# Performance work log

Hardware: AMD Instinct MI355X
Metric: run time of the kernel (lower is better)

The kernel has to match this reference:

```python
"""Hybrid interleaved decoder trunk: short gated convolution layers alternating with
LongNet-style dilated sliding-window attention layers, each followed by a dense SwiGLU FFN.

Inputs:
  x            (BATCH, SEQ, D_MODEL)           residual stream
  mix_norm     (DEPTH, D_MODEL)                RMSNorm gain before each token mixer
  ffn_norm     (DEPTH, D_MODEL)                RMSNorm gain before each FFN
  final_norm   (D_MODEL,)                      final RMSNorm gain
  conv_w_in    (N_CONV, D_MODEL, 3*D_MODEL)    combined projection -> [B gate | C gate | value]
  conv_kernel  (N_CONV, CONV_WIDTH, D_MODEL)   depthwise causal conv taps
  conv_w_out   (N_CONV, D_MODEL, D_MODEL)
  attn_w_qkv   (N_ATTN, D_MODEL, 3*D_MODEL)    single combined q/k/v projection (16 heads x 64)
  attn_w_out   (N_ATTN, D_MODEL, D_MODEL)
  rel_bias     (NUM_BUCKETS, N_HEADS)          T5 relative-position bias, shared by all layers
  ffn_w_gate   (DEPTH, D_MODEL, D_FF)
  ffn_w_up     (DEPTH, D_MODEL, D_FF)
  ffn_w_down   (DEPTH, D_FF, D_MODEL)
Output: (BATCH, SEQ, D_MODEL)
Layer i uses mixer (i mod 2): 0 -> short gated conv, 1 -> dilated attention.
"""
import math
import jax, jax.numpy as jnp
from jax import lax

D_MODEL = 1024
BATCH = 8
SEQ = 2048
DEPTH = 4

N_MIXERS = 2
N_HEADS = 16
HEAD_DIM = D_MODEL // N_HEADS
CONV_WIDTH = 3
BRANCHES = ((128, 1), (512, 4), (2048, 16))
NUM_BUCKETS = 32
MAX_DISTANCE = 2048
D_FF = ((8 * D_MODEL // 3 + 255) // 256) * 256
EPS = 1e-6
NEG_INF = -1e30


def rms_norm(x, g):
    xf = x.astype(jnp.float32)
    y = xf * lax.rsqrt(jnp.mean(xf * xf, axis=-1, keepdims=True) + EPS)
    return (y * g.astype(jnp.float32)).astype(x.dtype)


def t5_bucket(dist):
    """Causal T5 bucketing of non-negative distances into NUM_BUCKETS log-spaced buckets."""
    exact = NUM_BUCKETS // 2
    df = jnp.maximum(dist, 1).astype(jnp.float32)
    large = exact + (jnp.log(df / exact) / math.log(MAX_DISTANCE / exact)
                     * (NUM_BUCKETS - exact)).astype(jnp.int32)
    large = jnp.minimum(large, NUM_BUCKETS - 1)
    return jnp.where(dist < exact, dist, large)


def short_conv_mixer(h, w_in, conv_k, w_out):
    b, c, u = jnp.split(h @ w_in, 3, axis=-1)
    y = lax.conv_general_dilated(
        c * u, conv_k[:, None, :].astype(u.dtype),
        window_strides=(1,), padding=[(CONV_WIDTH - 1, 0)],
        dimension_numbers=("NWC", "WIO", "NWC"),
        feature_group_count=D_MODEL)
    return (b * y) @ w_out


def dilated_branch(q, k, v, rel_bias, window, dilation):
    """Query t attends to keys t - j*dilation, j = 0..window//dilation (causal).
    Keys are gathered by stride: positions are regrouped by residue mod dilation, which
    turns the pattern into a banded causal window over each strided subsequence.
    Returns normalised output (B,S,H,Dh) and log-denominator (B,S,H) in float32."""
    bsz, seq, nh, dh = q.shape
    blk = window // dilation
    L = seq // dilation
    nb = -(-L // blk)
    Lp = nb * blk

    def sub(t):
        t = t.reshape(bsz, L, dilation, nh, dh).transpose(0, 2, 1, 3, 4)
        t = jnp.pad(t, ((0, 0), (0, 0), (0, Lp - L), (0, 0), (0, 0)))
        return t.reshape(bsz, dilation, nb, blk, nh, dh)

    def with_prev(t):
        prev = jnp.pad(t, ((0, 0), (0, 0), (1, 0), (0, 0), (0, 0), (0, 0)))[:, :, :-1]
        return jnp.concatenate([prev, t], axis=3)

    qb = sub(q)
    kk = with_prev(sub(k))
    vv = with_prev(sub(v))

    s = jnp.einsum("brnqhd,brnkhd->brnhqk", qb, kk,
                   preferred_element_type=jnp.float32) * (HEAD_DIM ** -0.5)
    qi = jnp.arange(blk)[:, None]
    ki = jnp.arange(2 * blk)[None, :]
    rel = qi + blk - ki
    band = (rel >= 0) & (rel <= blk)
    valid_start = (jnp.arange(nb)[:, None, None] > 0) | (ki >= blk)[None]
    mask = band[None] & valid_start
    bias = rel_bias[t5_bucket(jnp.clip(rel, 0) * dilation)]
    s = s + bias.transpose(2, 0, 1).astype(jnp.float32)
    s = jnp.where(mask[:, None], s, NEG_INF)
    lse = jax.nn.logsumexp(s, axis=-1)
    p = jnp.exp(s - lse[..., None])
    o = jnp.einsum("brnhqk,brnkhd->brnqhd", p.astype(v.dtype), vv,
                   preferred_element_type=jnp.float32)

    o = o.reshape(bsz, dilation, Lp, nh, dh)[:, :, :L]
    o = o.transpose(0, 2, 1, 3, 4).reshape(bsz, seq, nh, dh)
    lse = lse.transpose(0, 1, 2, 4, 3).reshape(bsz, dilation, Lp, nh)[:, :, :L]
    lse = lse.transpose(0, 2, 1, 3).reshape(bsz, seq, nh)
    return o, lse


def dilated_attention_mixer(h, w_qkv, w_out, rel_bias):
    bsz, seq, _ = h.shape
    qkv = (h @ w_qkv).reshape(bsz, seq, 3, N_HEADS, HEAD_DIM)
    q, k, v = qkv[:, :, 0], qkv[:, :, 1], qkv[:, :, 2]
    outs, lses = [], []
    for window, dilation in BRANCHES:
        o, l = dilated_branch(q, k, v, rel_bias, window, dilation)
        outs.append(o)
        lses.append(l)
    alpha = jax.nn.softmax(jnp.stack(lses, axis=0), axis=0)
    o = jnp.sum(alpha[..., None] * jnp.stack(outs, axis=0), axis=0)
    return o.reshape(bsz, seq, D_MODEL).astype(h.dtype) @ w_out


def swiglu(h, w_gate, w_up, w_down):
    return (jax.nn.silu(h @ w_gate) * (h @ w_up)) @ w_down


def setup_inputs(seed: int = 0) -> dict:
    key = jax.random.key(seed)
    ks = jax.random.split(key, 14)
    n_conv = (DEPTH + 1) // 2
    n_attn = DEPTH // 2
    f32 = jnp.float32
    nrm = lambda k, shape, scale: jax.random.normal(k, shape, f32) * scale
    return {
        "x": nrm(ks[0], (BATCH, SEQ, D_MODEL), 1.0),
        "mix_norm": 1.0 + nrm(ks[1], (DEPTH, D_MODEL), 0.05),
        "ffn_norm": 1.0 + nrm(ks[2], (DEPTH, D_MODEL), 0.05),
        "final_norm": 1.0 + nrm(ks[3], (D_MODEL,), 0.05),
        "conv_w_in": nrm(ks[4], (n_conv, D_MODEL, 3 * D_MODEL), D_MODEL ** -0.5),
        "conv_kernel": nrm(ks[5], (n_conv, CONV_WIDTH, D_MODEL), CONV_WIDTH ** -0.5),
        "conv_w_out": nrm(ks[6], (n_conv, D_MODEL, D_MODEL), D_MODEL ** -0.5),
        "attn_w_qkv": nrm(ks[7], (n_attn, D_MODEL, 3 * D_MODEL), D_MODEL ** -0.5),
        "attn_w_out": nrm(ks[8], (n_attn, D_MODEL, D_MODEL), D_MODEL ** -0.5),
        "rel_bias": nrm(ks[9], (NUM_BUCKETS, N_HEADS), 0.2),
        "ffn_w_gate": nrm(ks[10], (DEPTH, D_MODEL, D_FF), D_MODEL ** -0.5),
        "ffn_w_up": nrm(ks[11], (DEPTH, D_MODEL, D_FF), D_MODEL ** -0.5),
        "ffn_w_down": nrm(ks[12], (DEPTH, D_FF, D_MODEL), D_FF ** -0.5),
    }


def reference(x, mix_norm, ffn_norm, final_norm, conv_w_in, conv_kernel, conv_w_out,
              attn_w_qkv, attn_w_out, rel_bias, ffn_w_gate, ffn_w_up, ffn_w_down):
    for i in range(DEPTH):
        h = rms_norm(x, mix_norm[i])
        j = i // N_MIXERS
        if i % N_MIXERS == 0:
            x = x + short_conv_mixer(h, conv_w_in[j], conv_kernel[j], conv_w_out[j])
        else:
            x = x + dilated_attention_mixer(h, attn_w_qkv[j], attn_w_out[j], rel_bias)
        h = rms_norm(x, ffn_norm[i])
        x = x + swiglu(h, ffn_w_gate[i], ffn_w_up[i], ffn_w_down[i])
    return rms_norm(x, final_norm)
```

## Files before the change

kernel.hip:

```cpp
#include <hip/hip_runtime.h>
#include <cstdio>
#include <cstdint>
namespace pg8 {
#define PG8_LAS __attribute__((address_space(3)))
typedef unsigned short bf16_t;
typedef short bf16x8 __attribute__((ext_vector_type(8)));
typedef float f32x4 __attribute__((ext_vector_type(4)));
typedef unsigned u32x4 __attribute__((ext_vector_type(4)));
constexpr int BM = 256, BK = 64, HALF = 128, HTB = HALF * BK * 2  , STAGE_BYTES = 8 * HTB, NXCD = 8, WGM = 4;

__host__ __device__ __forceinline__ int lds_byte(int r, int c) { const int st = (r >> 4) * 2 + (c >> 5), rr = r & 15, cc = c & 31, ob = rr * 64 + cc * 2; return st * 1024 + (ob ^ (((ob >> 9) & 1) << 5)); }
__host__ __device__ __forceinline__ void stage_rc(int b, int& R, int& C) { const int st = b / 1024, sb = b % 1024, swz = sb ^ (((sb >> 9) & 1) << 5); R = (st >> 1) * 16 + swz / 64; C = (st & 1) * 32 + (swz % 64) / 2; }
__host__ __device__ __forceinline__ int perm32(int rho) { const int n = rho >> 4, i = rho & 15; return 8 * (i >> 2) + 4 * n + (i & 3); }

struct Unit { int pm, pn, ord; };
struct Gemm { const bf16_t* A; const bf16_t* Bt; int M, N, K; };

struct StaticOrder {
    int nM, nN, nwg, G, c;
    __host__ __device__ void init(int M, int N, int G_, int c_) { nM = M / BM; nN = N / BM; nwg = nM * nN; G = G_; c = c_; }
    __host__ __device__ bool next(int i, Unit& u) const {
        const long L = (long)i * G + c; if (L >= nwg) return false;
        int wgid = (int)L; { const int q = nwg / NXCD, r = nwg % NXCD, xcd = wgid % NXCD, off = wgid / NXCD; wgid = (xcd < r ? xcd * (q + 1) : r * (q + 1) + (xcd - r) * q) + off; }
        const int nig = WGM * nN, gid = wgid / nig, fm = gid * WGM, gsz = (nM - fm) < WGM ? (nM - fm) : WGM;
// ... 5 lines not shown
};

constexpr int MROWS = 16384;
#ifndef USE_F16
#define USE_F16 0
#endif
typedef _Float16 h16x2 __attribute__((ext_vector_type(2))); typedef _Float16 h16x8 __attribute__((ext_vector_type(8))); typedef float f32x2c __attribute__((ext_vector_type(2)));
#if USE_F16
__device__ __forceinline__ unsigned cvt_pk_bf16(float lo, float hi) { const f32x2c v = {lo, hi}; return __builtin_bit_cast(unsigned, __builtin_convertvector(v, h16x2)); }
#define PG8_MFMA16(a, b, c) __builtin_amdgcn_mfma_f32_16x16x32_f16(__builtin_bit_cast(pg8::h16x8, (a)), __builtin_bit_cast(pg8::h16x8, (b)), (c), 0, 0, 0)
#else
typedef __bf16 bf16x2c __attribute__((ext_vector_type(2)));
__device__ __forceinline__ unsigned cvt_pk_bf16(float lo, float hi) { const f32x2c v = {lo, hi}; return __builtin_bit_cast(unsigned, __builtin_convertvector(v, bf16x2c)); }
#define PG8_MFMA16(a, b, c) __builtin_amdgcn_mfma_f32_16x16x32_bf16((a), (b), (c), 0, 0, 0)
#endif
__device__ __forceinline__ u32x4 pack8(const f32x4 v0, const f32x4 v1) { u32x4 w; w.x = cvt_pk_bf16(v0[0], v0[1]); w.y = cvt_pk_bf16(v0[2], v0[3]); w.z = cvt_pk_bf16(v1[0], v1[1]); w.w = cvt_pk_bf16(v1[2], v1[3]); return w; }
__device__ __forceinline__ float row_rstd(const float* ssq, int row) {
    const float s = (ssq[row] + ssq[MROWS + row]) + (ssq[2 * MROWS + row] + ssq[3 * MROWS + row]);
    return __builtin_amdgcn_rsqf(s * (1.0f / 1024.0f) + 1e-6f);
}
#define XPOSE_SETUP(stg_, wr_, wc_, fr_, fq_) const int xp_lane = (fq_) * 16 + (fr_), xp_tr = xp_lane >> 2, xp_tc = xp_lane & 3; PG8_LAS unsigned char* const xp_sl = (stg_) + ((wr_) * 4 + (wc_)) * 2048; \
    const int xp_wo = (fr_) * 64 + (((fq_) ^ ((fr_) >> 2)) << 4), xp_ro = xp_tr * 64 + ((xp_tc ^ (xp_tr >> 2)) << 4)
__device__ __forceinline__ u32x4 xpose_turn(PG8_LAS unsigned char* slot, int wo, int ro, const u32x4 v) { *(PG8_LAS u32x4*)(slot + wo) = v; return *(const PG8_LAS u32x4*)(slot + ro); }
#define XPOSE_TURN(slot_, v_) xpose_turn(xp_sl + (slot_) * 1024, xp_wo, xp_ro, (v_))
struct EpiQKV {
    static constexpr bool PERM = true, AFTER_DRAIN = false;
    bf16_t* O; const PG8_LAS float* rs; float c2; PG8_LAS unsigned char* stg;
    __device__ __forceinline__ void operator()(const f32x4 (&acc)[2][2][4][2], const Unit& u, int wr, int wc, int fr, int fq) const {
        XPOSE_SETUP(stg, wr, wc, fr, fq);
        const int row0 = u.pm * BM + wr * 64 + xp_tr, col0 = u.pn * BM + wc * 32 + 8 * xp_tc;
        const float sc = (u.pn < 4) ? c2 : 1.0f;
#pragma unroll
        for (int ai = 0; ai < 2; ++ai)
#pragma unroll
            for (int m = 0; m < 4; ++m) { const int row = row0 + ai * HALF + m * 16; const float rs = this->rs[u.ord * BM + ai * HALF + wr * 64 + m * 16 + fr] * sc; bf16_t* rowp = O + (size_t)row * 3072 + col0;
#pragma unroll
                for (int bj = 0; bj < 2; ++bj) *(u32x4*)(rowp + bj * HALF) = XPOSE_TURN(bj, pack8(acc[ai][bj][m][0] * rs, acc[ai][bj][m][1] * rs)); }
    }
};
struct EpiConvIn {
    static constexpr bool PERM = true, AFTER_DRAIN = false;
    bf16_t* Bo; bf16_t* CU; const PG8_LAS float* rs; PG8_LAS unsigned char* stg;
    __device__ __forceinline__ void operator()(const f32x4 (&acc)[2][2][4][2], const Unit& u, int wr, int wc, int fr, int fq) const {
        XPOSE_SETUP(stg, wr, wc, fr, fq);
        const int row0 = u.pm * BM + wr * 64 + xp_tr;
        if (u.pn < 4) {
            const int col0 = u.pn * BM + wc * 32 + 8 * xp_tc;
#pragma unroll
            for (int ai = 0; ai < 2; ++ai)
#pragma unroll
                for (int m = 0; m < 4; ++m) { const int row = row0 + ai * HALF + m * 16; const float rs = this->rs[u.ord * BM + ai * HALF + wr * 64 + m * 16 + fr]; bf16_t* rowp = Bo + (size_t)row * 1024 + col0;
#pragma unroll
                    for (int bj = 0; bj < 2; ++bj) *(u32x4*)(rowp + bj * HALF) = XPOSE_TURN(bj, pack8(acc[ai][bj][m][0] * rs, acc[ai][bj][m][1] * rs)); }
        } else {
            const int col0 = (u.pn - 4) * HALF + wc * 32 + 8 * xp_tc;
#pragma unroll
            for (int ai = 0; ai < 2; ++ai)
#pragma unroll
                for (int m = 0; m < 4; ++m) { const int row = row0 + ai * HALF + m * 16; const float rs = this->rs[u.ord * BM + ai * HALF + wr * 64 + m * 16 + fr]; const float rs2 = rs * rs;
                    *(u32x4*)(CU + (size_t)row * 1024 + col0) = XPOSE_TURN(m & 1, pack8(acc[ai][0][m][0] * acc[ai][1][m][0] * rs2, acc[ai][0][m][1] * acc[ai][1][m][1] * rs2)); }
        }
    }
};
__device__ __forceinline__ f32x4 swiglu4(const f32x4 g, const f32x4 u, float rs) {
    const f32x4 gk = g * (rs * -1.4426950408889634f);
    f32x4 t; t[0] = __builtin_amdgcn_exp2f(gk[0]); t[1] = __builtin_amdgcn_exp2f(gk[1]); t[2] = __builtin_amdgcn_exp2f(gk[2]); t[3] = __builtin_amdgcn_exp2f(gk[3]);
    const f32x4 d = t + 1.0f;
    f32x4 r; r[0] = __builtin_amdgcn_rcpf(d[0]); r[1] = __builtin_amdgcn_rcpf(d[1]); r[2] = __builtin_amdgcn_rcpf(d[2]); r[3] = __builtin_amdgcn_rcpf(d[3]);
    return (g * u) * (r * (rs * rs));
}
struct EpiSwiGLU {
    static constexpr bool PERM = true, AFTER_DRAIN = false;
    bf16_t* Hd; const PG8_LAS float* rs; PG8_LAS unsigned char* stg;
    __device__ __forceinline__ void operator()(const f32x4 (&acc)[2][2][4][2], const Unit& u, int wr, int wc, int fr, int fq) const {
        XPOSE_SETUP(stg, wr, wc, fr, fq);
        const int row0 = u.pm * BM + wr * 64 + xp_tr, col0 = u.pn * HALF + wc * 32 + 8 * xp_tc;
#pragma unroll
        for (int ai = 0; ai < 2; ++ai)
#pragma unroll
            for (int m = 0; m < 4; ++m) { const int row = row0 + ai * HALF + m * 16; const float rs = this->rs[u.ord * BM + ai * HALF + wr * 64 + m * 16 + fr];
                *(u32x4*)(Hd + (size_t)row * 2816 + col0) = XPOSE_TURN(m & 1, pack8(swiglu4(acc[ai][0][m][0], acc[ai][1][m][0], rs), swiglu4(acc[ai][0][m][1], acc[ai][1][m][1], rs))); }
    }
};
__device__ __forceinline__ void unpack8f(const u32x4 w, f32x4& a, f32x4& b) {
#if USE_F16
    const unsigned w0 = w.x, w1 = w.y, w2 = w.z, w3 = w.w;
    const f32x2c p0 = __builtin_convertvector(__builtin_bit_cast(h16x2, w0), f32x2c), p1 = __builtin_convertvector(__builtin_bit_cast(h16x2, w1), f32x2c);
    const f32x2c p2 = __builtin_convertvector(__builtin_bit_cast(h16x2, w2), f32x2c), p3 = __builtin_convertvector(__builtin_bit_cast(h16x2, w3), f32x2c);
    a[0] = p0.x; a[1] = p0.y; a[2] = p1.x; a[3] = p1.y; b[0] = p2.x; b[1] = p2.y; b[2] = p3.x; b[3] = p3.y;
#else
    a[0] = __builtin_bit_cast(float, w.x << 16); a[1] = __builtin_bit_cast(float, w.x & 0xffff0000u); a[2] = __builtin_bit_cast(float, w.y << 16); a[3] = __builtin_bit_cast(float, w.y & 0xffff0000u);
    b[0] = __builtin_bit_cast(float, w.z << 16); b[1] = __builtin_bit_cast(float, w.z & 0xffff0000u); b[2] = __builtin_bit_cast(float, w.w << 16); b[3] = __builtin_bit_cast(float, w.w & 0xffff0000u);
#endif
}
struct EpiRes {
    static constexpr bool PERM = true, AFTER_DRAIN = true;
    bf16_t* xb; float* ssq;
    __device__ __forceinline__ void fused(f32x4 (&acc)[2][2][4][2], const Unit& u, int wr, int wc, int fr, int fq, PG8_LAS unsigned char* lds, int wid, int lane) const {
        PG8_LAS float* P = (PG8_LAS float*)lds;
        const int col0 = u.pn * BM + wc * 32 + 8 * fq;
        u32x4 xr[2][4][2];
#pragma unroll
        for (int ai = 0; ai < 2; ++ai)
#pragma unroll
            for (int m = 0; m < 4; ++m) { const size_t off = (size_t)(u.pm * BM + ai * HALF + wr * 64 + m * 16 + fr) * 1024 + col0;
#pragma unroll
                for (int bj = 0; bj < 2; ++bj) xr[ai][m][bj] = *(const u32x4*)(xb + off + bj * HALF); }
#pragma unroll
        for (int ai = 0; ai < 2; ++ai)
#pragma unroll
            for (int m = 0; m < 4; ++m) { const int rl = ai * HALF + wr * 64 + m * 16 + fr; const size_t off = (size_t)(u.pm * BM + rl) * 1024 + col0; float s = 0.f;
#pragma unroll
                for (int bj = 0; bj < 2; ++bj) { f32x4 x0, x1; unpack8f(xr[ai][m][bj], x0, x1);
                    const f32x4 v0 = acc[ai][bj][m][0] + x0, v1 = acc[ai][bj][m][1] + x1;
                    *(u32x4*)(xb + off + bj * HALF) = pack8(v0, v1);
                    s += (v0[0] * v0[0] + v0[1] * v0[1]) + (v0[2] * v0[2] + v0[3] * v0[3]) + (v1[0] * v1[0] + v1[1] * v1[1]) + (v1[2] * v1[2] + v1[3] * v1[3]); }
                s += __shfl_xor(s, 16); s += __shfl_xor(s, 32);
                if (fq == 0) P[rl * 4 + wc] = s; }
        asm volatile("s_waitcnt lgkmcnt(0)" ::: "memory"); __builtin_amdgcn_s_barrier(); asm volatile("" ::: "memory");
        const int t = wid * 64 + lane;
        if (t < 256) { const f32x4 p = *(const PG8_LAS f32x4*)(P + t * 4); ssq[(size_t)u.pn * MROWS + u.pm * BM + t] = (p[0] + p[1]) + (p[2] + p[3]); }
    }
};

template <class Epi, class Sched, bool ALIGN_EPI = false, bool SP2 = false>
__device__ __forceinline__ void gemm_phase(PG8_LAS unsigned char* lds, const Gemm g, const Sched& S, const Epi& E) {
    const int tid = threadIdx.x, wid = __builtin_amdgcn_readfirstlane(tid >> 6), lane = tid & 63, wr = wid >> 2, wc = wid & 3, fr = lane & 15, fq = lane >> 4;
    const int K = g.K, nt = K / BK;
    unsigned voffA[2], voffB[2];
#pragma unroll
    for (int i = 0; i < 2; ++i) { int R, C; stage_rc(tid * 16 + i * 8192, R, C); const int Rb = Epi::PERM ? ((R & ~31) + perm32(R & 31)) : R;
        voffA[i] = (unsigned)(R * K + C) * 2u; voffB[i] = (unsigned)(Rb * K + C) * 2u; }
    const size_t kstep = (size_t)(BK * 2);
    const size_t hstep = (size_t)HALF * K * 2;
    const size_t tstep = 2 * hstep;
    const unsigned ldsw = (unsigned)wid * 1024u;
    const int aoff = lds_byte(wr * 64 + fr, fq * 8), boff = lds_byte(wc * 32 + fr, fq * 8);
#define PG8_SA(b, h) (((b) * 2 + (h)) * HTB)
#define PG8_SB(b, h) ((4 + (b) * 2 + (h)) * HTB)
#define PG8_STAGE(bufoff, gbase, voff) do { _Pragma("unroll") for (int _i = 0; _i < 2; ++_i) \
        __builtin_amdgcn_global_load_lds((const unsigned*)((const char*)(gbase) + (voff)[_i]), (PG8_LAS unsigned*)(lds + (bufoff) + ldsw + _i * 8192), 16, 0, 0); } while (0)
#define PG8_LDA(dst, b, h) do { _Pragma("unroll") for (int m = 0; m < 4; ++m) _Pragma("unroll") for (int k = 0; k < 2; ++k) dst[m][k] = *(const PG8_LAS bf16x8*)(lds + PG8_SA(b, h) + aoff + m * 2048 + k * 1024); } while (0)
#define PG8_LDB(dst, b, h) do { _Pragma("unroll") for (int n = 0; n < 2; ++n) _Pragma("unroll") for (int k = 0; k < 2; ++k) dst[n][k] = *(const PG8_LAS bf16x8*)(lds + PG8_SB(b, h) + boff + n * 2048 + k * 1024); } while (0)
#define PG8_MMA(ai, bj, At, Bt) do { __builtin_amdgcn_s_setprio(1); _Pragma("unroll") for (int m = 0; m < 4; ++m) _Pragma("unroll") for (int n = 0; n < 2; ++n) _Pragma("unroll") for (int k = 0; k < 2; ++k) \
        acc[ai][bj][m][n] = PG8_MFMA16(Bt[n][k], At[m][k], acc[ai][bj][m][n]); __builtin_amdgcn_s_setprio(0); } while (0)
#define PG8_WAIT_V(n) asm volatile("s_waitcnt vmcnt(" #n ")" ::: "memory")
#define PG8_WAIT_L(n) asm volatile("s_waitcnt lgkmcnt(" #n ")" ::: "memory")
#define PG8_BAR __builtin_amdgcn_s_barrier()
#define PG8_SCHED __builtin_amdgcn_sched_barrier(0)
    Unit cur, nxt; int ui = 0;
    if (!S.next(0, cur)) return;
    f32x4 acc[2][2][4][2];
#pragma unroll
    for (int a = 0; a < 2; ++a)
#pragma unroll
        for (int b = 0; b < 2; ++b)
#pragma unroll
            for (int m = 0; m < 4; ++m)
#pragma unroll
                for (int n = 0; n < 2; ++n) acc[a][b][m][n] = (f32x4){0.f, 0.f, 0.f, 0.f};
    bf16x8 At[4][2], B0[2][2], B1[2][2];
    const char* cA = (const char*)g.A + (size_t)cur.pm * tstep; const char* cB = (const char*)g.Bt + (size_t)cur.pn * tstep;
    S.a_ready(cur);
    if constexpr (SP2) {
        PG8_STAGE(PG8_SB(0, 0), cB, voffB); PG8_STAGE(PG8_SB(0, 1), cB + hstep, voffB); PG8_STAGE(PG8_SA(0, 0), cA, voffA); PG8_STAGE(PG8_SA(0, 1), cA + hstep, voffA);
        S.after_first_stage();
        if (wr == 1) PG8_BAR;
        PG8_WAIT_V(2); PG8_BAR;
        PG8_STAGE(PG8_SB(1, 0), cB + kstep, voffB); PG8_STAGE(PG8_SA(1, 0), cA + kstep, voffA); PG8_STAGE(PG8_SB(1, 1), cB + hstep + kstep, voffB);
        PG8_WAIT_V(6); PG8_BAR;
    } else {
        PG8_STAGE(PG8_SB(0, 0), cB, voffB); PG8_STAGE(PG8_SA(0, 0), cA, voffA); PG8_STAGE(PG8_SB(0, 1), cB + hstep, voffB); PG8_STAGE(PG8_SA(0, 1), cA + hstep, voffA);
        if (wr == 1) PG8_BAR;
        PG8_WAIT_V(4); PG8_BAR;
        PG8_STAGE(PG8_SB(1, 0), cB + kstep, voffB); PG8_STAGE(PG8_SA(1, 0), cA + kstep, voffA); PG8_STAGE(PG8_SB(1, 1), cB + hstep + kstep, voffB);
        PG8_WAIT_V(6); PG8_BAR;
    }
    for (;;) {
        const bool has_next = S.next(ui + 1, nxt);
        const char* nA = has_next ? (const char*)g.A + (size_t)nxt.pm * tstep : cA; const char* nB = has_next ? (const char*)g.Bt + (size_t)nxt.pn * tstep : cB;
        for (int t = 0; t < nt; t += 2) {
            const bool last = (t == nt - 2);
            const char* a1 = cA + (size_t)(t + 1) * kstep;
            const char* a2 = last ? nA : cA + (size_t)(t + 2) * kstep; const char* b2 = last ? nB : cB + (size_t)(t + 2) * kstep;
            const char* a3 = a2 + kstep; const char* b3 = b2 + kstep;
            if (last && has_next) S.a_ready(nxt);
            if constexpr (SP2) {
            PG8_LDB(B0, 0, 0); PG8_LDB(B1, 0, 1); PG8_SCHED; PG8_LDA(At, 0, 0); PG8_STAGE(PG8_SA(1, 1), a1 + hstep, voffA);
            PG8_WAIT_V(8); PG8_WAIT_L(0); PG8_BAR; PG8_MMA(0, 0, At, B0); PG8_MMA(0, 1, At, B1); PG8_BAR; PG8_SCHED;
            PG8_LDA(At, 0, 1); PG8_STAGE(PG8_SB(0, 0), b2, voffB); PG8_STAGE(PG8_SB(0, 1), b2 + hstep, voffB); PG8_STAGE(PG8_SA(0, 0), a2, voffA);
            PG8_WAIT_V(8); PG8_WAIT_L(0); PG8_BAR; PG8_MMA(1, 0, At, B0); PG8_MMA(1, 1, At, B1); PG8_BAR; PG8_SCHED;
            PG8_LDB(B0, 1, 0); PG8_LDB(B1, 1, 1); PG8_SCHED; PG8_LDA(At, 1, 0); PG8_STAGE(PG8_SA(0, 1), a2 + hstep, voffA);
            PG8_WAIT_V(8); PG8_WAIT_L(0); PG8_BAR; PG8_MMA(0, 0, At, B0); PG8_MMA(0, 1, At, B1); PG8_BAR; PG8_SCHED;
            PG8_LDA(At, 1, 1); PG8_STAGE(PG8_SB(1, 0), b3, voffB); PG8_STAGE(PG8_SB(1, 1), b3 + hstep, voffB); PG8_STAGE(PG8_SA(1, 0), a3, voffA);
            PG8_WAIT_V(8); PG8_WAIT_L(0); PG8_BAR; PG8_MMA(1, 0, At, B0); PG8_MMA(1, 1, At, B1); PG8_BAR; PG8_SCHED;
            } else {
            PG8_LDB(B0, 0, 0); PG8_SCHED; PG8_LDA(At, 0, 0); PG8_STAGE(PG8_SA(1, 1), a1 + hstep, voffA);
            PG8_WAIT_L(8); PG8_BAR; PG8_WAIT_L(0); PG8_MMA(0, 0, At, B0); PG8_BAR; PG8_SCHED;
            PG8_LDB(B1, 0, 1); PG8_STAGE(PG8_SB(0, 0), b2, voffB);
            PG8_BAR; PG8_WAIT_L(0); PG8_MMA(0, 1, At, B1); PG8_BAR;
            PG8_LDA(At, 0, 1); PG8_STAGE(PG8_SA(0, 0), a2, voffA);
            PG8_BAR; PG8_WAIT_L(0); PG8_MMA(1, 0, At, B0); PG8_BAR; PG8_SCHED;
            PG8_STAGE(PG8_SB(0, 1), b2 + hstep, voffB);
            PG8_WAIT_V(6); PG8_BAR; PG8_MMA(1, 1, At, B1); PG8_BAR;
            PG8_LDB(B0, 1, 0); PG8_SCHED; PG8_LDA(At, 1, 0); PG8_STAGE(PG8_SA(0, 1), a2 + hstep, voffA);
            PG8_WAIT_L(8); PG8_BAR; PG8_WAIT_L(0); PG8_MMA(0, 0, At, B0); PG8_BAR; PG8_SCHED;
            PG8_LDB(B1, 1, 1); PG8_STAGE(PG8_SB(1, 0), b3, voffB);
            PG8_BAR; PG8_WAIT_L(0); PG8_MMA(0, 1, At, B1); PG8_BAR;
            PG8_LDA(At, 1, 1); PG8_STAGE(PG8_SA(1, 0), a3, voffA);
            PG8_BAR; PG8_WAIT_L(0); PG8_MMA(1, 0, At, B0); PG8_BAR; PG8_SCHED;
            PG8_STAGE(PG8_SB(1, 1), b3 + hstep, voffB);
            PG8_WAIT_V(6); PG8_BAR; PG8_MMA(1, 1, At, B1); PG8_BAR;
            }
        }
        if constexpr (ALIGN_EPI) { if (wr == 0) PG8_BAR; }
        if constexpr (!Epi::AFTER_DRAIN) { E(acc, cur, wr, wc, fr, fq);
#if defined(DUP_EPI)
            asm volatile("" ::: "memory"); E(acc, cur, wr, wc, fr, fq);
#endif
            S.done(cur); }
        if (!has_next) break;
#pragma unroll
        for (int a = 0; a < 2; ++a)
#pragma unroll
            for (int b = 0; b < 2; ++b)
#pragma unroll
                for (int m = 0; m < 4; ++m)
#pragma unroll
                    for (int n = 0; n < 2; ++n) acc[a][b][m][n] = (f32x4){0.f, 0.f, 0.f, 0.f};
        cur = nxt; cA = nA; cB = nB; ++ui;
        if constexpr (ALIGN_EPI) { if (wr == 1) PG8_BAR; }
    }
    PG8_WAIT_V(0);
    if constexpr (!ALIGN_EPI) { if (wr == 0) PG8_BAR; }
    PG8_BAR;
    if constexpr (Epi::AFTER_DRAIN) { E.fused(acc, cur, wr, wc, fr, fq, lds, wid, lane); S.done(cur); }
#undef PG8_SA
#undef PG8_SB
#undef PG8_STAGE
#undef PG8_LDA
#undef PG8_LDB
#undef PG8_MMA
#undef PG8_WAIT_V
#undef PG8_WAIT_L
#undef PG8_BAR
#undef PG8_SCHED
}
}

constexpr int NWAVES = 8;
constexpr int BATCH = 8, SEQ = 2048, D = 1024, DEPTH = 4, NH = 16, HD = 64, FF = 2816, NB = 32;
constexpr int M = BATCH * SEQ;
constexpr float C2 = 0.125f * 1.4426950408889634f;
constexpr float LOG2E = 1.4426950408889634f;

constexpr size_t MiB = 1u << 20;
constexpr size_t WS_CTL = 0, CTL_ZERO_BYTES = 64 * 1024;
constexpr size_t WS_SSQ = 1 * MiB;
constexpr size_t WS_W = 2 * MiB;
constexpr size_t W_IN_OFF = 0, W_OUT_OFF = (size_t)3072 * 1024 * 2, W_GU_OFF = W_OUT_OFF + (size_t)1024 * 1024 * 2, W_DN_OFF = W_GU_OFF + (size_t)5632 * 1024 * 2;
constexpr size_t W_LAYER = W_DN_OFF + (size_t)1024 * 2816 * 2;
constexpr size_t WS_XB = 100 * MiB;
constexpr size_t WS_ACT = 132 * MiB;
constexpr size_t WS_MIX = 228 * MiB;
constexpr size_t WS_END = 260 * MiB;
static_assert(WS_W + 4 * W_LAYER <= WS_XB && WS_MIX + (size_t)M * D * 2 <= WS_END, "d_ws map");
constexpr int CW_TMO = 0;
constexpr int CW_BAR = 1024;

constexpr int RING_OFF = 0, RING_BYTES = 131072;
constexpr int LDS_BYTES = 163840;
constexpr int LDSCTL_OFF = LDS_BYTES - 1024, MISC_OFF = LDSCTL_OFF + 320;

#define GAS __attribute__((address_space(1)))
#define LAS __attribute__((address_space(3)))
typedef unsigned short bf16;
typedef unsigned v4u __attribute__((ext_vector_type(4)));
typedef float f32x4 __attribute__((ext_vector_type(4)));
// ... 422 lines not shown
            ls = osum[0];
          }
        }
#undef ATT_QK
#undef ATT_PV
        v4u m0w[4], o1w[4];
        if (PH == 1) {
#pragma unroll
            for (int i = 0; i < 4; ++i) { const int row = i * 8 + (lane >> 3), ch = lane & 7;
                const size_t off = (rowb + (size_t)((m0 + row) * dil + res)) * 1024 + h * 64 + ch * 8;
                m0w[i] = *(const GAS v4u*)(MIXp + off); o1w[i] = *(const GAS v4u*)(O1p + off); }
        }
        if (hi == 0) wsf[c31] = __builtin_amdgcn_rcpf(ls);
        float a0w = 0.f, a1w = 0.f, a2w = 0.f;
        if (PH == 1) {
            const float l2 = mx + __builtin_amdgcn_logf(ls), l0 = l0n, l1 = l1n;
            const float mm = fmaxf(l2, fmaxf(l0, l1)); const float w0 = __builtin_amdgcn_exp2f(l0 - mm), w1 = __builtin_amdgcn_exp2f(l1 - mm), w2 = __builtin_amdgcn_exp2f(l2 - mm);
            const float iw = __builtin_amdgcn_rcpf(w0 + w1 + w2);
            if (hi == 0) { wsf[32 + 3 * c31 + 0] = w0 * iw; wsf[32 + 3 * c31 + 1] = w1 * iw; wsf[32 + 3 * c31 + 2] = w2 * iw; }
        }
        LDS_WAIT(); asm volatile("" ::: "memory");
        LAS bf16* stg = (LAS bf16*)wl;
#pragma unroll
        for (int r = 0; r < 16; ++r) { const int qr = crow(r, hi); const float rl = wsf[qr];
            const unsigned pk = cvtpk(o[0][r] * rl, o[1][r] * rl);
            stg[qr * 64 + c31] = (bf16)(pk & 0xffffu); stg[qr * 64 + 32 + c31] = (bf16)(pk >> 16); }
        LDS_WAIT(); asm volatile("" ::: "memory");
        if (PH == 0) {
            bf16* Odst = (g == 0) ? MIXp : O1p;
#pragma unroll
            for (int i = 0; i < 4; ++i) { const int row = i * 8 + (lane >> 3), ch = lane & 7; const v4u v = *(const LAS v4u*)(stg + row * 64 + ch * 8);
                *(GAS v4u*)(Odst + (rowb + (size_t)((m0 + row) * dil + res)) * 1024 + h * 64 + ch * 8) = v; }
            if (hi == 0) LSE[((size_t)g * M + rowb + tq) * NH + h] = mx + __builtin_amdgcn_logf(ls);
        } else {
#pragma unroll
            for (int i = 0; i < 4; ++i) { const int row = i * 8 + (lane >> 3), ch = lane & 7;
                a0w = wsf[32 + 3 * row + 0]; a1w = wsf[32 + 3 * row + 1]; a2w = wsf[32 + 3 * row + 2];
                const size_t off = (rowb + (size_t)((m0 + row) * dil + res)) * 1024 + h * 64 + ch * 8;
                float f0[8], f1[8], f2[8]; unpack8(m0w[i], f0); unpack8(o1w[i], f1); unpack8(*(const LAS v4u*)(stg + row * 64 + ch * 8), f2);
                float y[8];
#pragma unroll
                for (int e = 0; e < 8; ++e) y[e] = a0w * f0[e] + a1w * f1[e] + a2w * f2[e];
                v4u ov; ov.x = pk2(y[0], y[1]); ov.y = pk2(y[2], y[3]); ov.z = pk2(y[4], y[5]); ov.w = pk2(y[6], y[7]);
                *(GAS v4u*)(MIXp + off) = ov; }
        }
        LDS_WAIT(); asm volatile("" ::: "memory");
    }
    __syncthreads();
#undef ATT_CHUNK
#undef ATT_LOADCHUNK
#undef ATT_LOADQ
}
}

__device__ __forceinline__ void final_norm_pass(Frame& F, const bf16* xb, const float* g, float* out) {
    const int gw = F.vcu * NWAVES + F.wave;
    f32x4 gv[4];
#pragma unroll
    for (int q = 0; q < 2; ++q) { gv[2 * q] = ((const GAS f32x4*)g)[128 * q + 2 * F.lane]; gv[2 * q + 1] = ((const GAS f32x4*)g)[128 * q + 2 * F.lane + 1]; }
    v4u xw[8][2];
#pragma unroll
    for (int kk = 0; kk < 8; ++kk) { const int m = SEQ * (gw >> 8) + (gw & 255) + 256 * kk; const GAS v4u* xr = (const GAS v4u*)(xb + (size_t)m * D) + F.lane; xw[kk][0] = xr[0]; xw[kk][1] = xr[64]; }
#pragma unroll
    for (int kk = 0; kk < 8; ++kk) { const int m = SEQ * (gw >> 8) + (gw & 255) + 256 * kk;
        float v[2][8]; float s = 0.f;
#pragma unroll
        for (int q = 0; q < 2; ++q) { unpack8(xw[kk][q], v[q]);
#pragma unroll
            for (int e = 0; e < 8; ++e) s += v[q][e] * v[q][e]; }
        const float rstd = 1.0f / sqrtf(wave_sum(s) * (1.0f / D) + 1e-6f);
        GAS f32x4* o = (GAS f32x4*)(out + (size_t)m * D);
#pragma unroll
        for (int q = 0; q < 2; ++q) {
            __builtin_nontemporal_store((f32x4){v[q][0], v[q][1], v[q][2], v[q][3]} * rstd * gv[2 * q], &o[128 * q + 2 * F.lane]);
            __builtin_nontemporal_store((f32x4){v[q][4], v[q][5], v[q][6], v[q][7]} * rstd * gv[2 * q + 1], &o[128 * q + 2 * F.lane + 1]); }
    }
}


constexpr int RSTD_OFF = RING_BYTES;
constexpr int XPOSE_OFF = RSTD_OFF + 6144;
static_assert(XPOSE_OFF + 8 * 2048 <= LDSCTL_OFF, "epilogue turn slots");
struct RstdOrder : pg8::StaticOrder {
    float p[3][4]; LAS float* tab; int tid;
    __device__ __forceinline__ void load(Frame& F, const float* ssq) {
        tab = (LAS float*)(F.lds + RSTD_OFF); tid = F.tid;
        pg8::Unit u;
#pragma unroll
        for (int k = 0; k < 3; ++k) { const int ui = 2 * k + (tid >> 8);
            if (next(ui, u)) { const int row = u.pm * 256 + (tid & 255);
#pragma unroll
                for (int q = 0; q < 4; ++q) p[k][q] = ssq[(size_t)q * M + row]; }
            else {
#pragma unroll
                for (int q = 0; q < 4; ++q) p[k][q] = 1.0f; } }
    }
    __device__ __forceinline__ void after_first_stage() const {
#pragma unroll
        for (int k = 0; k < 3; ++k) tab[(2 * k + (tid >> 8)) * 256 + (tid & 255)] = __builtin_amdgcn_rsqf(((p[k][0] + p[k][1]) + (p[k][2] + p[k][3])) * (1.0f / 1024.0f) + 1e-6f);
    }
};

struct EpiResFinal {
    static constexpr bool PERM = true, AFTER_DRAIN = true;
    const bf16* xb; float* ssq; const float* gfin; float* out; const XcdBarrier* bar; unsigned* lseq; bool local_mode; bool do_final;
    __device__ __forceinline__ void fused(pg8::f32x4 (&acc)[2][2][4][2], const pg8::Unit& u, int wr, int wc, int fr, int fq, LAS unsigned char* lds, int wid, int lane) const {
        LAS float* Pt = (LAS float*)lds;
        LAS float* Rt = (LAS float*)(lds + 4096);
        const int col0 = u.pn * 256 + wc * 32 + 8 * fq;
        pg8::u32x4 xr[2][4][2];
#pragma unroll
        for (int ai = 0; ai < 2; ++ai)
#pragma unroll
            for (int m = 0; m < 4; ++m) { const size_t off = (size_t)(u.pm * 256 + ai * 128 + wr * 64 + m * 16 + fr) * 1024 + col0;
#pragma unroll
                for (int bj = 0; bj < 2; ++bj) xr[ai][m][bj] = *(const pg8::u32x4*)(xb + off + bj * 128); }
#pragma unroll
        for (int ai = 0; ai < 2; ++ai)
#pragma unroll
            for (int m = 0; m < 4; ++m) { const int rl = ai * 128 + wr * 64 + m * 16 + fr; float s = 0.f;
#pragma unroll
                for (int bj = 0; bj < 2; ++bj) { pg8::f32x4 x0, x1; pg8::unpack8f(xr[ai][m][bj], x0, x1);
                    const pg8::f32x4 v0 = acc[ai][bj][m][0] + x0, v1 = acc[ai][bj][m][1] + x1;
                    acc[ai][bj][m][0] = v0; acc[ai][bj][m][1] = v1;
                    s += (v0[0] * v0[0] + v0[1] * v0[1]) + (v0[2] * v0[2] + v0[3] * v0[3]) + (v1[0] * v1[0] + v1[1] * v1[1]) + (v1[2] * v1[2] + v1[3] * v1[3]); }
                s += __shfl_xor(s, 16); s += __shfl_xor(s, 32);
                if (fq == 0) Pt[rl * 4 + wc] = s; }
        LDS_WAIT(); __syncthreads();
        const int t = wid * 64 + lane;
        if (t < 256) { const pg8::f32x4 p = *(const LAS pg8::f32x4*)(Pt + t * 4); ssq[(size_t)u.pn * M + u.pm * 256 + t] = (p[0] + p[1]) + (p[2] + p[3]); }
        if (!do_final) return;
        if (local_mode) xcc_local_barrier(*bar, *lseq); else xcd_barrier(*bar);
        if (t < 256) { const int row = u.pm * 256 + t;
            const float sq = (ssq[row] + ssq[(size_t)M + row]) + (ssq[(size_t)2 * M + row] + ssq[(size_t)3 * M + row]);
            Rt[t] = 1.0f / sqrtf(sq * (1.0f / D) + 1e-6f); }
        pg8::f32x4 gv[2][2];
#pragma unroll
        for (int bj = 0; bj < 2; ++bj) { gv[bj][0] = *(const GAS pg8::f32x4*)(gfin + col0 + bj * 128); gv[bj][1] = *(const GAS pg8::f32x4*)(gfin + col0 + bj * 128 + 4); }
        LDS_WAIT(); __syncthreads();
#pragma unroll
        for (int ai = 0; ai < 2; ++ai)
#pragma unroll
            for (int m = 0; m < 4; ++m) { const int rl = ai * 128 + wr * 64 + m * 16 + fr; const float rs = Rt[rl];
                float* orow = out + (size_t)(u.pm * 256 + rl) * 1024 + col0;
#pragma unroll
                for (int bj = 0; bj < 2; ++bj) {
                    __builtin_nontemporal_store(acc[ai][bj][m][0] * rs * gv[bj][0], (GAS pg8::f32x4*)(orow + bj * 128));
                    __builtin_nontemporal_store(acc[ai][bj][m][1] * rs * gv[bj][1], (GAS pg8::f32x4*)(orow + bj * 128 + 4)); } }
    }
};

#ifndef ATTN_SIMPLE
#define ATTN_SIMPLE 0
#endif
#ifndef DUP_G1
#define DUP_G1 0
#endif
#ifndef DUP_G3
#define DUP_G3 0
#endif
#ifndef DUP_P0
#define DUP_P0 0
#endif
#ifndef DUP_BAR
#define DUP_BAR 0
#endif
#ifndef NO_LOCAL
#define NO_LOCAL 0
#endif
#ifndef DUP_ATT
#define DUP_ATT 0
#endif
#ifndef DUP_CONV
#define DUP_CONV 0
#endif
constexpr int NPHASE = 2 + 6 * DEPTH;
struct Args { const float* in[13]; float* out; unsigned char* ws; int ph_lo, ph_hi; };
__global__ void __launch_bounds__(NWAVES * 64, 2) mk_fwd(Args args) {
    extern __shared__ __attribute__((aligned(16))) unsigned char lds[];
    Frame F;
    F.lds = (LAS unsigned char*)lds;
    F.MISC = (volatile LAS unsigned*)(F.lds + MISC_OFF);
    F.tid = threadIdx.x; F.lane = F.tid & 63; F.wave = __builtin_amdgcn_readfirstlane(F.tid >> 6);
    F.G = gridDim.x; { const int bx = blockIdx.x; F.vcu = (F.G % 8 == 0) ? (bx % 8) * (F.G / 8) + bx / 8 : bx; }
    unsigned char* ws = args.ws;
    F.ctl = (gu32*)(ws + WS_CTL);
    Ptrs P;
    P.x = args.in[0]; P.mix_norm = args.in[1]; P.ffn_norm = args.in[2]; P.final_norm = args.in[3]; P.conv_w_in = args.in[4]; P.conv_kernel = args.in[5]; P.conv_w_out = args.in[6];
    P.attn_w_qkv = args.in[7]; P.attn_w_out = args.in[8]; P.rel_bias = args.in[9]; P.w_gate = args.in[10]; P.w_up = args.in[11]; P.w_down = args.in[12]; P.out = args.out; P.ws = ws;
    for (int u = F.tid; u < (LDS_BYTES - LDSCTL_OFF) / 4; u += NWAVES * 64) ((LAS unsigned*)(F.lds + LDSCTL_OFF))[u] = 0u;
    __syncthreads();
    XcdBarrier bar = xcd_barrier_post((unsigned*)(F.ctl + CW_BAR), F.MISC + 8);
    int cid = (int)blockIdx.x;
    bool local_mode = false; unsigned lseq = 0u;
    bf16* XB = (bf16*)(ws + WS_XB); float* SSQ = (float*)(ws + WS_SSQ); bf16* ACT = (bf16*)(ws + WS_ACT); bf16* MIX = (bf16*)(ws + WS_MIX);
    const int lo = args.ph_lo, hi = args.ph_hi;
#define IN(k) (lo <= (k) && (k) < hi)
#if DUP_G1
#define REPG1(...) { __VA_ARGS__ __VA_ARGS__ }
#else
#define REPG1(...) __VA_ARGS__
#endif
#if DUP_G3
#define REPG3(...) { __VA_ARGS__ __VA_ARGS__ }
#else
#define REPG3(...) __VA_ARGS__
#endif
#if DUP_ATT
#define REPATT(...) { __VA_ARGS__ __syncthreads(); __VA_ARGS__ }
#else
#define REPATT(...) __VA_ARGS__
#endif
#if DUP_CONV
#define REPCONV(...) { __VA_ARGS__ __syncthreads(); __VA_ARGS__ }
#else
#define REPCONV(...) __VA_ARGS__
#endif
#define SEAMG(k) do { if (IN(k) && IN((k) + 1)) { xcd_barrier(bar); if (DUP_BAR) xcd_barrier(bar); } } while (0)
#define SEAM(k) do { if (IN(k) && IN((k) + 1)) { if (local_mode) xcc_local_barrier(bar, lseq); else xcd_barrier(bar); if (DUP_BAR) { if (local_mode) xcc_local_barrier(bar, lseq); else xcd_barrier(bar); } } } while (0)
    if (IN(0)) { p0_prologue(F, P); if (DUP_P0) { __syncthreads(); p0_prologue(F, P); } } SEAMG(0);
    if (lo == 0 && hi == NPHASE && F.G == 256 && !NO_LOCAL) {
        if (F.tid == 0) { unsigned ok = 1u;
#pragma unroll
            for (unsigned jx = 0; jx < 16; ++jx) { const unsigned cx = xb_ld(&bar.bar[XB_XCNT(jx)]); ok &= (cx == (jx < 8u ? 32u : 0u)) ? 1u : 0u; }
            F.MISC[11] = ok; }
        __syncthreads();
        local_mode = F.MISC[11] != 0u;
        if (local_mode) { const int rank = (int)F.MISC[10], xcc = (int)bar.x; cid = rank * 8 + xcc; F.vcu = xcc * 32 + rank; }
    }
#define LAYER(li) do { \
        constexpr int j = (li) >> 1; constexpr bool is_attn = ((li) & 1) != 0; constexpr int p0 = 1 + 6 * (li); \
        const unsigned char* wl = ws + WS_W + (size_t)(li) * W_LAYER; \
        if (IN(p0)) REPG1({ pg8::Gemm g{XB, (const bf16*)(wl + W_IN_OFF), M, 3072, 1024}; RstdOrder S; S.init(M, 3072, F.G, cid); S.load(F, SSQ); \
            if (is_attn) { pg8::EpiQKV E{ACT, (const LAS float*)(F.lds + RSTD_OFF), C2, F.lds + XPOSE_OFF}; pg8::gemm_phase<pg8::EpiQKV, RstdOrder, true, true>(F.lds + RING_OFF, g, S, E); } \
            else { pg8::EpiConvIn E{ACT, ACT + (size_t)M * 1024, (const LAS float*)(F.lds + RSTD_OFF), F.lds + XPOSE_OFF}; pg8::gemm_phase<pg8::EpiConvIn, RstdOrder, true, true>(F.lds + RING_OFF, g, S, E); } }) \
        SEAM(p0); \
        if (IN(p0 + 1)) { if (is_attn) REPATT({ if (ATTN_SIMPLE) attn_simple(F, ACT, P.rel_bias, MIX); else att::attn_phase<0>(F, ACT, P.rel_bias, MIX, (bf16*)P.out, (float*)((char*)P.out + 32 * MiB)); }) \
                          else REPCONV({ conv_pass(F, ACT, ACT + (size_t)M * 1024, P.conv_kernel + (size_t)j * 3 * 1024, MIX); }) } \
        SEAM(p0 + 1); \
        if (is_attn && !ATTN_SIMPLE) { if (IN(p0 + 2)) att::attn_phase<1>(F, ACT, P.rel_bias, MIX, (bf16*)P.out, (float*)((char*)P.out + 32 * MiB)); SEAM(p0 + 2); } \
        if (IN(p0 + 3)) { pg8::Gemm g{MIX, (const bf16*)(wl + W_OUT_OFF), M, 1024, 1024}; pg8::StaticOrder S; S.init(M, 1024, F.G, cid); \
            pg8::EpiRes E{XB, SSQ}; pg8::gemm_phase<pg8::EpiRes, pg8::StaticOrder, false, true>(F.lds + RING_OFF, g, S, E); } \
        SEAM(p0 + 3); \
        if (IN(p0 + 4)) REPG3({ pg8::Gemm g{XB, (const bf16*)(wl + W_GU_OFF), M, 5632, 1024}; RstdOrder S; S.init(M, 5632, F.G, cid); S.load(F, SSQ); \
            pg8::EpiSwiGLU E{ACT, (const LAS float*)(F.lds + RSTD_OFF), F.lds + XPOSE_OFF}; pg8::gemm_phase<pg8::EpiSwiGLU, RstdOrder, true, true>(F.lds + RING_OFF, g, S, E); }) \
        if (IN(p0 + 4)) { if ((li) + 1 < DEPTH && cid >= 128) { __syncthreads(); convert_layer_weights(F, P, (li) + 1, (cid - 128) * NWAVES + F.wave, 128 * NWAVES, 0); } }   \
        SEAM(p0 + 4); \
        if (IN(p0 + 5)) { pg8::Gemm g{ACT, (const bf16*)(wl + W_DN_OFF), M, 1024, 2816}; pg8::StaticOrder S; S.init(M, 1024, F.G, cid); \
            if ((li) + 1 < DEPTH) { pg8::EpiRes E{XB, SSQ}; pg8::gemm_phase<pg8::EpiRes, pg8::StaticOrder, false, true>(F.lds + RING_OFF, g, S, E); } \
            else { EpiResFinal E{XB, SSQ, P.final_norm, P.out, &bar, &lseq, local_mode, IN(NPHASE - 1)}; pg8::gemm_phase<EpiResFinal, pg8::StaticOrder, false, true>(F.lds + RING_OFF, g, S, E); } } \
        if ((li) + 1 < DEPTH) SEAMG(p0 + 5); \
    } while (0)
    LAYER(0); LAYER(1); LAYER(2); LAYER(3);
}

#ifndef MK_PER_PHASE
#define MK_PER_PHASE 0
#endif
extern "C" void kernel_launch(void* const* d_in, const int* in_sizes, int n_in, void* d_out, int out_size, void* d_ws, size_t ws_size, hipStream_t stream) {
    static int grid = 0;
    if (grid == 0) {
        if (n_in != 13 || in_sizes[0] != M * D || out_size != M * D || ws_size < WS_END) { fprintf(stderr, "kernel_launch: unexpected shapes (n_in %d, in0 %d, out %d, ws %zu)\n", n_in, n_in > 0 ? in_sizes[0] : -1, out_size, ws_size); grid = -1; return; }
        int dev = 0, cus = 0, per_cu = 0;
        if (hipGetDevice(&dev) != hipSuccess || hipDeviceGetAttribute(&cus, hipDeviceAttributeMultiprocessorCount, dev) != hipSuccess) { grid = -1; return; }
        if (hipFuncSetAttribute((const void*)mk_fwd, hipFuncAttributeMaxDynamicSharedMemorySize, LDS_BYTES) != hipSuccess) { fprintf(stderr, "kernel_launch: hipFuncSetAttribute failed\n"); grid = -1; return; }
        if (hipOccupancyMaxActiveBlocksPerMultiprocessor(&per_cu, (const void*)mk_fwd, NWAVES * 64, LDS_BYTES) != hipSuccess || per_cu < 1) { fprintf(stderr, "kernel_launch: occupancy query says %d blocks per CU\n", per_cu); (void)hipGetLastError(); grid = -1; return; }
        grid = cus;
        if (grid != 256) fprintf(stderr, "kernel_launch: %d CUs; this kernel is laid out for 256\n", grid);
    }
    if (grid < 0) return;
    (void)hipMemsetAsync((char*)d_ws + WS_CTL, 0, CTL_ZERO_BYTES, stream);
    Args a{};
    for (int i = 0; i < 13; ++i) a.in[i] = (const float*)d_in[i];
    a.out = (float*)d_out; a.ws = (unsigned char*)d_ws;
#if MK_PER_PHASE
    for (int ph = 0; ph < NPHASE; ++ph) { a.ph_lo = ph; a.ph_hi = ph + 1; hipLaunchKernelGGL(mk_fwd, dim3(grid), dim3(NWAVES * 64), LDS_BYTES, stream, a); }
#else
    a.ph_lo = 0; a.ph_hi = NPHASE;
    hipLaunchKernelGGL(mk_fwd, dim3(grid), dim3(NWAVES * 64), LDS_BYTES, stream, a);
#endif
}
```

Before: 1.630 ms.

## Split last-layer FFN gate/up tail wave into half-M tiles and reorder weight conversion

In the last layer's gate/up GEMM with a 256-workgroup grid, the regular scheduler is capped at five tiles per workgroup. The leftover tiles are then split into two half-height (128-row) units processed by paired workgroups through a new HalfOrder scheduler and a half-M GEMM path that skips the second A-half MMAs. This is meant to balance the tail wave of tiles across all CUs. Separately, the next layer's weight conversion is split into two parts, one before and one after the gate/up GEMM, to overlap it differently. The cost is extra scheduler complexity, and the half tiles reuse the full B load and so have lower arithmetic intensity.

```diff
diff --git a/kernel.hip b/kernel.hip
--- a/kernel.hip
+++ b/kernel.hip
@@ -111,6 +111,18 @@
                 *(u32x4*)(Hd + (size_t)row * 2816 + col0) = XPOSE_TURN(m & 1, pack8(swiglu4(acc[ai][0][m][0], acc[ai][1][m][0], rs), swiglu4(acc[ai][0][m][1], acc[ai][1][m][1], rs))); }
     }
 };
+struct EpiSwiGLUHalf {
+    static constexpr bool PERM = true, AFTER_DRAIN = false;
+    bf16_t* Hd; const PG8_LAS float* rs; PG8_LAS unsigned char* stg;
+    __device__ __forceinline__ void operator()(const f32x4 (&acc)[2][2][4][2], const Unit& u, int wr, int wc, int fr, int fq) const {
+        XPOSE_SETUP(stg, wr, wc, fr, fq);
+        const int hf = u.ord >> 8;
+        const int row0 = u.pm * BM + hf * HALF + wr * 64 + xp_tr, col0 = u.pn * HALF + wc * 32 + 8 * xp_tc;
+#pragma unroll
+        for (int m = 0; m < 4; ++m) { const int row = row0 + m * 16; const float rs = this->rs[hf * HALF + wr * 64 + m * 16 + fr];
+            *(u32x4*)(Hd + (size_t)row * 2816 + col0) = XPOSE_TURN(m & 1, pack8(swiglu4(acc[0][0][m][0], acc[0][1][m][0], rs), swiglu4(acc[0][0][m][1], acc[0][1][m][1], rs))); }
+    }
+};
 __device__ __forceinline__ void unpack8f(const u32x4 w, f32x4& a, f32x4& b) {
 #if USE_F16
     const unsigned w0 = w.x, w1 = w.y, w2 = w.z, w3 = w.w;
@@ -152,7 +164,7 @@
     }
 };
 
-template <class Epi, class Sched, bool ALIGN_EPI = false, bool SP2 = false>
+template <class Epi, class Sched, bool ALIGN_EPI = false, bool SP2 = false, bool HALFM = false>
 __device__ __forceinline__ void gemm_phase(PG8_LAS unsigned char* lds, const Gemm g, const Sched& S, const Epi& E) {
     const int tid = threadIdx.x, wid = __builtin_amdgcn_readfirstlane(tid >> 6), lane = tid & 63, wr = wid >> 2, wc = wid & 3, fr = lane & 15, fq = lane >> 4;
     const int K = g.K, nt = K / BK;
@@ -189,7 +201,7 @@
 #pragma unroll
                 for (int n = 0; n < 2; ++n) acc[a][b][m][n] = (f32x4){0.f, 0.f, 0.f, 0.f};
     bf16x8 At[4][2], B0[2][2], B1[2][2];
-    const char* cA = (const char*)g.A + (size_t)cur.pm * tstep; const char* cB = (const char*)g.Bt + (size_t)cur.pn * tstep;
+    const char* cA = (const char*)g.A + (size_t)cur.pm * tstep + (HALFM ? (size_t)(cur.ord >> 8) * hstep : (size_t)0); const char* cB = (const char*)g.Bt + (size_t)cur.pn * tstep;
     S.a_ready(cur);
     if constexpr (SP2) {
         PG8_STAGE(PG8_SB(0, 0), cB, voffB); PG8_STAGE(PG8_SB(0, 1), cB + hstep, voffB); PG8_STAGE(PG8_SA(0, 0), cA, voffA); PG8_STAGE(PG8_SA(0, 1), cA + hstep, voffA);
@@ -207,7 +219,7 @@
     }
     for (;;) {
         const bool has_next = S.next(ui + 1, nxt);
-        const char* nA = has_next ? (const char*)g.A + (size_t)nxt.pm * tstep : cA; const char* nB = has_next ? (const char*)g.Bt + (size_t)nxt.pn * tstep : cB;
+        const char* nA = has_next ? (const char*)g.A + (size_t)nxt.pm * tstep + (HALFM ? (size_t)(nxt.ord >> 8) * hstep : (size_t)0) : cA; const char* nB = has_next ? (const char*)g.Bt + (size_t)nxt.pn * tstep : cB;
         for (int t = 0; t < nt; t += 2) {
             const bool last = (t == nt - 2);
             const char* a1 = cA + (size_t)(t + 1) * kstep;
@@ -217,12 +229,12 @@
             if constexpr (SP2) {
             PG8_LDB(B0, 0, 0); PG8_LDB(B1, 0, 1); PG8_SCHED; PG8_LDA(At, 0, 0); PG8_STAGE(PG8_SA(1, 1), a1 + hstep, voffA);
             PG8_WAIT_V(8); PG8_WAIT_L(0); PG8_BAR; PG8_MMA(0, 0, At, B0); PG8_MMA(0, 1, At, B1); PG8_BAR; PG8_SCHED;
-            PG8_LDA(At, 0, 1); PG8_STAGE(PG8_SB(0, 0), b2, voffB); PG8_STAGE(PG8_SB(0, 1), b2 + hstep, voffB); PG8_STAGE(PG8_SA(0, 0), a2, voffA);
-            PG8_WAIT_V(8); PG8_WAIT_L(0); PG8_BAR; PG8_MMA(1, 0, At, B0); PG8_MMA(1, 1, At, B1); PG8_BAR; PG8_SCHED;
+            if constexpr (!HALFM) PG8_LDA(At, 0, 1); PG8_STAGE(PG8_SB(0, 0), b2, voffB); PG8_STAGE(PG8_SB(0, 1), b2 + hstep, voffB); PG8_STAGE(PG8_SA(0, 0), a2, voffA);
+            PG8_WAIT_V(8); PG8_WAIT_L(0); PG8_BAR; if constexpr (!HALFM) { PG8_MMA(1, 0, At, B0); PG8_MMA(1, 1, At, B1); } PG8_BAR; PG8_SCHED;
             PG8_LDB(B0, 1, 0); PG8_LDB(B1, 1, 1); PG8_SCHED; PG8_LDA(At, 1, 0); PG8_STAGE(PG8_SA(0, 1), a2 + hstep, voffA);
             PG8_WAIT_V(8); PG8_WAIT_L(0); PG8_BAR; PG8_MMA(0, 0, At, B0); PG8_MMA(0, 1, At, B1); PG8_BAR; PG8_SCHED;
-            PG8_LDA(At, 1, 1); PG8_STAGE(PG8_SB(1, 0), b3, voffB); PG8_STAGE(PG8_SB(1, 1), b3 + hstep, voffB); PG8_STAGE(PG8_SA(1, 0), a3, voffA);
-            PG8_WAIT_V(8); PG8_WAIT_L(0); PG8_BAR; PG8_MMA(1, 0, At, B0); PG8_MMA(1, 1, At, B1); PG8_BAR; PG8_SCHED;
+            if constexpr (!HALFM) PG8_LDA(At, 1, 1); PG8_STAGE(PG8_SB(1, 0), b3, voffB); PG8_STAGE(PG8_SB(1, 1), b3 + hstep, voffB); PG8_STAGE(PG8_SA(1, 0), a3, voffA);
+            PG8_WAIT_V(8); PG8_WAIT_L(0); PG8_BAR; if constexpr (!HALFM) { PG8_MMA(1, 0, At, B0); PG8_MMA(1, 1, At, B1); } PG8_BAR; PG8_SCHED;
             } else {
             PG8_LDB(B0, 0, 0); PG8_SCHED; PG8_LDA(At, 0, 0); PG8_STAGE(PG8_SA(1, 1), a1 + hstep, voffA);
             PG8_WAIT_L(8); PG8_BAR; PG8_WAIT_L(0); PG8_MMA(0, 0, At, B0); PG8_BAR; PG8_SCHED;
@@ -811,7 +823,8 @@
 constexpr int XPOSE_OFF = RSTD_OFF + 6144;
 static_assert(XPOSE_OFF + 8 * 2048 <= LDSCTL_OFF, "epilogue turn slots");
 struct RstdOrder : pg8::StaticOrder {
-    float p[3][4]; LAS float* tab; int tid;
+    float p[3][4]; LAS float* tab; int tid; int cap = 1 << 20;
+    __device__ __forceinline__ bool next(int i, pg8::Unit& u) const { return i < cap && pg8::StaticOrder::next(i, u); }
     __device__ __forceinline__ void load(Frame& F, const float* ssq) {
         tab = (LAS float*)(F.lds + RSTD_OFF); tid = F.tid;
         pg8::Unit u;
@@ -828,6 +841,25 @@
 #pragma unroll
         for (int k = 0; k < 3; ++k) tab[(2 * k + (tid >> 8)) * 256 + (tid & 255)] = __builtin_amdgcn_rsqf(((p[k][0] + p[k][1]) + (p[k][2] + p[k][3])) * (1.0f / 1024.0f) + 1e-6f);
     }
+};
+
+struct HalfOrder {
+    pg8::StaticOrder S6; int hf; float p[4]; LAS float* tab; int tid;
+    __device__ __forceinline__ void init(int G, int cid) { S6.init(M, 5632, G, 8 * ((cid >> 3) >> 1) + (cid & 7)); hf = (cid >> 3) & 1; }
+    __device__ __forceinline__ bool next(int i, pg8::Unit& u) const { if (i != 0 || !S6.next(5, u)) return false; u.ord = hf << 8; return true; }
+    __device__ __forceinline__ void load(Frame& F, const float* ssq) {
+        tab = (LAS float*)(F.lds + RSTD_OFF); tid = F.tid;
+        pg8::Unit u;
+        if (tid < 256 && next(0, u)) { const int row = u.pm * 256 + tid;
+#pragma unroll
+            for (int q = 0; q < 4; ++q) p[q] = ssq[(size_t)q * M + row]; }
+        else {
+#pragma unroll
+            for (int q = 0; q < 4; ++q) p[q] = 1.0f; }
+    }
+    __device__ __forceinline__ void after_first_stage() const { if (tid < 256) tab[tid] = __builtin_amdgcn_rsqf(((p[0] + p[1]) + (p[2] + p[3])) * (1.0f / 1024.0f) + 1e-6f); }
+    __device__ __forceinline__ void a_ready(const pg8::Unit&) const {}
+    __device__ __forceinline__ void done(const pg8::Unit&) const {}
 };
 
 struct EpiResFinal {
@@ -971,9 +1003,12 @@
         if (IN(p0 + 3)) { pg8::Gemm g{MIX, (const bf16*)(wl + W_OUT_OFF), M, 1024, 1024}; pg8::StaticOrder S; S.init(M, 1024, F.G, cid); \
             pg8::EpiRes E{XB, SSQ}; pg8::gemm_phase<pg8::EpiRes, pg8::StaticOrder, false, true>(F.lds + RING_OFF, g, S, E); } \
         SEAM(p0 + 3); \
-        if (IN(p0 + 4)) REPG3({ pg8::Gemm g{XB, (const bf16*)(wl + W_GU_OFF), M, 5632, 1024}; RstdOrder S; S.init(M, 5632, F.G, cid); S.load(F, SSQ); \
-            pg8::EpiSwiGLU E{ACT, (const LAS float*)(F.lds + RSTD_OFF), F.lds + XPOSE_OFF}; pg8::gemm_phase<pg8::EpiSwiGLU, RstdOrder, true, true>(F.lds + RING_OFF, g, S, E); }) \
-        if (IN(p0 + 4)) { if ((li) + 1 < DEPTH && cid >= 128) { __syncthreads(); convert_layer_weights(F, P, (li) + 1, (cid - 128) * NWAVES + F.wave, 128 * NWAVES, 0); } }   \
+        if (IN(p0 + 4)) { if ((li) + 1 < DEPTH && cid >= 128) { convert_layer_weights(F, P, (li) + 1, (cid - 128) * NWAVES + F.wave, 128 * NWAVES, 1); __syncthreads(); } } \
+        if (IN(p0 + 4)) REPG3({ pg8::Gemm g{XB, (const bf16*)(wl + W_GU_OFF), M, 5632, 1024}; RstdOrder S; S.init(M, 5632, F.G, cid); if ((li) + 1 == DEPTH && F.G == 256) S.cap = 5; S.load(F, SSQ); \
+            pg8::EpiSwiGLU E{ACT, (const LAS float*)(F.lds + RSTD_OFF), F.lds + XPOSE_OFF}; pg8::gemm_phase<pg8::EpiSwiGLU, RstdOrder, true, true>(F.lds + RING_OFF, g, S, E); \
+            if ((li) + 1 == DEPTH && F.G == 256) { HalfOrder H; H.init(F.G, cid); H.load(F, SSQ); \
+                pg8::EpiSwiGLUHalf E2{ACT, (const LAS float*)(F.lds + RSTD_OFF), F.lds + XPOSE_OFF}; pg8::gemm_phase<pg8::EpiSwiGLUHalf, HalfOrder, true, true, true>(F.lds + RING_OFF, g, H, E2); } }) \
+        if (IN(p0 + 4)) { if ((li) + 1 < DEPTH && cid >= 128) { __syncthreads(); convert_layer_weights(F, P, (li) + 1, (cid - 128) * NWAVES + F.wave, 128 * NWAVES, 2); } } \
         SEAM(p0 + 4); \
         if (IN(p0 + 5)) { pg8::Gemm g{ACT, (const bf16*)(wl + W_DN_OFF), M, 1024, 2816}; pg8::StaticOrder S; S.init(M, 1024, F.G, cid); \
             if ((li) + 1 < DEPTH) { pg8::EpiRes E{XB, SSQ}; pg8::gemm_phase<pg8::EpiRes, pg8::StaticOrder, false, true>(F.lds + RING_OFF, g, S, E); } \
```

Measured after the change: 1.628 ms (median of 3 runs). No clear change (-0.1%).
